# Kernel optimization log

Measured on AMD Instinct MI355X. Metric: run time of the kernel, lower is better.

The kernel has to match this reference:

```python
"""Hybrid streaming-encoder residual block (DEPTH post-norm layers).

Each layer: one combined input projection of the residual stream x whose columns
are partitioned between two parallel head groups (Hymba style):
  group A: HGRN2 gated linear recurrence with state expansion (4 heads, 128x128 state)
  group B: mLSTM matrix memory (4 heads, qk dim 64, v dim 128), stabilised chunkwise form
Head-group outputs are normalised, gated, concatenated and mapped by one output
projection; DeepNorm post-LN residual x <- LN(alpha*x + mixer(x)); then a SwiGLU FFN
with the same DeepNorm post-LN; then a gated per-layer input embedding is added.

Inputs:  x (BATCH, SEQ, D_MODEL) float32, p (DEPTH, BATCH, SEQ, 256) float32, weights.
Output:  (BATCH, SEQ, D_MODEL).
"""
import jax, jax.numpy as jnp
from jax import lax

D_MODEL = 1024
BATCH = 4
SEQ = 8192
DEPTH = 1

CHUNK = 64
PLE_DIM = 256
HG_HEADS = 4
HG_DK = 128
HG_DV = (D_MODEL // 2) // HG_HEADS
HG_WIDTH = HG_HEADS * HG_DV
ML_HEADS = 4
ML_DV = (D_MODEL // 2) // ML_HEADS
ML_DQK = ML_DV // 2
ML_WIDTH = ML_HEADS * ML_DV
MIX_WIDTH = HG_WIDTH + ML_WIDTH
CONV_K = 4
D_FF = ((8 * D_MODEL + 3 * 256 - 1) // (3 * 256)) * 256
ALPHA = float((2 * DEPTH) ** 0.25)
BETA = float((8 * DEPTH) ** -0.25)
LN_EPS = 1e-5
RMS_EPS = 1e-6
ML_I_BIAS = -2.0
ML_F_BIAS_LO = 3.0
ML_F_BIAS_HI = 6.0
PROJ_SIZES = (
    HG_HEADS * HG_DK,
    HG_HEADS * HG_DK,
    HG_WIDTH,
    HG_WIDTH,
    ML_HEADS * ML_DQK,
    ML_HEADS * ML_DQK,
    ML_WIDTH,
    ML_WIDTH,
    ML_HEADS,
    ML_HEADS,
)
PROJ_WIDTH = sum(PROJ_SIZES)


def _split_cols(u):
    idx, acc = [], 0
    for s in PROJ_SIZES[:-1]:
        acc += s
        idx.append(acc)
    return jnp.split(u, idx, axis=-1)


def layer_norm(x, g, b):
    xf = x.astype(jnp.float32)
    mu = jnp.mean(xf, -1, keepdims=True)
    var = jnp.mean(jnp.square(xf - mu), -1, keepdims=True)
    return ((xf - mu) * lax.rsqrt(var + LN_EPS)).astype(x.dtype) * g + b


def head_rms_norm(h, g):
    hf = h.astype(jnp.float32)
    hf = hf * lax.rsqrt(jnp.mean(hf * hf, -1, keepdims=True) + RMS_EPS)
    B, S, H, Dh = h.shape
    return hf.reshape(B, S, H * Dh).astype(g.dtype) * g


def causal_conv(x, w, b):
    S = x.shape[1]
    xp = jnp.pad(x, ((0, 0), (CONV_K - 1, 0), (0, 0)))
    out = xp[:, 0:S] * w[0]
    for k in range(1, CONV_K):
        out = out + xp[:, k:k + S] * w[k]
    return out + b


def to_chunks(t):
    B, S, H, D = t.shape
    return t.reshape(B, S // CHUNK, CHUNK, H, D).transpose(1, 0, 3, 2, 4)


def gate_chunks(t):
    B, S, H = t.shape
    return t.reshape(B, S // CHUNK, CHUNK, H).transpose(1, 0, 3, 2)


def from_chunks(t):
    N, B, H, C, D = t.shape
    return t.transpose(1, 0, 3, 2, 4).reshape(B, N * C, H, D)


def hgrn2_mixer(q, log_f, k, v):
    """HGRN2: S_t = diag(f_t) S_{t-1} + k_t outer v_t (k_t = 1 - f_t); o_t = S_t^T q_t.
    q, log_f, k: [B,S,H,DK]; v: [B,S,H,DV] -> [B,S,H,DV]. Chunkwise, exact."""
    B, S, H, DK = q.shape
    DV = v.shape[-1]
    mask = jnp.tril(jnp.ones((CHUNK, CHUNK), dtype=bool))[:, :, None]

    def step(state, inp):
        q_, g_, k_, v_ = inp
        b = jnp.cumsum(g_, axis=2)
        diff = b[:, :, :, None, :] - b[:, :, None, :, :]
        decay = jnp.exp(jnp.where(mask, diff, -jnp.inf))
        scores = jnp.einsum('bhtd,bhsd,bhtsd->bhts', q_, k_, decay)
        o_intra = jnp.einsum('bhts,bhsv->bhtv', scores, v_)
        o_inter = jnp.einsum('bhtd,bhdv->bhtv', q_ * jnp.exp(b), state)
        b_last = b[:, :, -1:, :]
        k_dec = k_ * jnp.exp(b_last - b)
        new_state = jnp.exp(b_last[:, :, 0, :])[..., None] * state + jnp.einsum('bhsd,bhsv->bhdv', k_dec, v_)
        return new_state, o_intra + o_inter

    state0 = jnp.zeros((B, H, DK, DV), jnp.float32)
    _, o = lax.scan(step, state0, (to_chunks(q), to_chunks(log_f), to_chunks(k), to_chunks(v)))
    return from_chunks(o).astype(v.dtype)


def mlstm_mixer(q, k, v, i_pre, log_f):
    """mLSTM: C_t = f_t C_{t-1} + i_t k_t v_t^T, n_t = f_t n_{t-1} + i_t k_t,
    h_t = (q_t^T C_t) / max(|n_t . q_t|, 1), i_t = exp(i_pre), f_t = sigmoid.
    Stabilised with running max m (state kept scaled by exp(-m)); chunkwise-parallel.
    q,k: [B,S,H,DQK]; v: [B,S,H,DV]; i_pre, log_f: [B,S,H] -> [B,S,H,DV]."""
    B, S, H, DQK = q.shape
    DV = v.shape[-1]
    q = q * (DQK ** -0.5)
    mask = jnp.tril(jnp.ones((CHUNK, CHUNK), dtype=bool))

    def step(carry, inp):
        C_st, n_st, m_st = carry
        q_, k_, v_, ig, lf = inp
        g = jnp.cumsum(lf, axis=-1)
        dmat = g[..., :, None] - g[..., None, :] + ig[..., None, :]
        dmat = jnp.where(mask, dmat, -jnp.inf)
        m_inter = g + m_st[..., None]
        m_t = jnp.maximum(m_inter, jnp.max(dmat, -1))
        w_intra = jnp.exp(dmat - m_t[..., None])
        w_inter = jnp.exp(m_inter - m_t)
        qk = jnp.einsum('bhtd,bhsd->bhts', q_, k_) * w_intra
        num = jnp.einsum('bhts,bhsv->bhtv', qk, v_) + w_inter[..., None] * jnp.einsum('bhtd,bhdv->bhtv', q_, C_st)
        den = jnp.sum(qk, -1) + w_inter * jnp.einsum('bhtd,bhd->bht', q_, n_st)
        h = num / jnp.maximum(jnp.abs(den), jnp.exp(-m_t))[..., None]
        g_last = g[..., -1]
        a = g_last[..., None] - g + ig
        m_new = jnp.maximum(g_last + m_st, jnp.max(a, -1))
        ws = jnp.exp(a - m_new[..., None])
        w_old = jnp.exp(g_last + m_st - m_new)
        C_new = w_old[..., None, None] * C_st + jnp.einsum('bhs,bhsd,bhsv->bhdv', ws, k_, v_)
        n_new = w_old[..., None] * n_st + jnp.einsum('bhs,bhsd->bhd', ws, k_)
        return (C_new, n_new, m_new), h

    carry0 = (jnp.zeros((B, H, DQK, DV), jnp.float32),
              jnp.zeros((B, H, DQK), jnp.float32),
              jnp.zeros((B, H), jnp.float32))
    _, h = lax.scan(step, carry0, (to_chunks(q), to_chunks(k), to_chunks(v),
                                   gate_chunks(i_pre), gate_chunks(log_f)))
    return from_chunks(h).astype(v.dtype)


def setup_inputs(seed: int = 0) -> dict:
    key = jax.random.key(seed)
    ks = jax.random.split(key, 20)
    f32 = jnp.float32
    nrm = lambda k, shape, scale: jax.random.normal(k, shape, f32) * scale
    x = nrm(ks[0], (BATCH, SEQ, D_MODEL), 1.0)
    p = nrm(ks[1], (DEPTH, BATCH, SEQ, PLE_DIM), 1.0)
    w_in = nrm(ks[2], (DEPTH, D_MODEL, PROJ_WIDTH), D_MODEL ** -0.5)
    b_in = nrm(ks[3], (DEPTH, PROJ_WIDTH), 0.02)
    ig_off = PROJ_WIDTH - 2 * ML_HEADS
    fg_off = PROJ_WIDTH - ML_HEADS
    b_in = b_in.at[:, ig_off:fg_off].add(ML_I_BIAS)
    b_in = b_in.at[:, fg_off:].add(jnp.linspace(ML_F_BIAS_LO, ML_F_BIAS_HI, ML_HEADS, dtype=f32))
    hg_lb_logits = nrm(ks[4], (DEPTH + 1, HG_HEADS * HG_DK), 0.5)
    ml_conv_w = nrm(ks[5], (DEPTH, CONV_K, 2 * ML_HEADS * ML_DQK), CONV_K ** -0.5)
    ml_conv_b = nrm(ks[6], (DEPTH, 2 * ML_HEADS * ML_DQK), 0.02)
    hg_norm_g = 1.0 + nrm(ks[7], (DEPTH, HG_WIDTH), 0.02)
    ml_norm_g = 1.0 + nrm(ks[8], (DEPTH, ML_WIDTH), 0.02)
    w_out = nrm(ks[9], (DEPTH, MIX_WIDTH, D_MODEL), BETA * MIX_WIDTH ** -0.5)
    ln1_g = 1.0 + nrm(ks[10], (DEPTH, D_MODEL), 0.02)
    ln1_b = nrm(ks[11], (DEPTH, D_MODEL), 0.02)
    w_ffn_gate = nrm(ks[12], (DEPTH, D_MODEL, D_FF), D_MODEL ** -0.5)
    w_ffn_up = nrm(ks[13], (DEPTH, D_MODEL, D_FF), D_MODEL ** -0.5)
    w_ffn_down = nrm(ks[14], (DEPTH, D_FF, D_MODEL), BETA * D_FF ** -0.5)
    ln2_g = 1.0 + nrm(ks[15], (DEPTH, D_MODEL), 0.02)
    ln2_b = nrm(ks[16], (DEPTH, D_MODEL), 0.02)
    ple_w_proj = nrm(ks[17], (DEPTH, PLE_DIM, D_MODEL), PLE_DIM ** -0.5)
    ple_w_gate = nrm(ks[18], (DEPTH, D_MODEL, D_MODEL), D_MODEL ** -0.5)
    ple_b_gate = nrm(ks[19], (DEPTH, D_MODEL), 0.02)
    return {"x": x, "p": p, "w_in": w_in, "b_in": b_in, "hg_lb_logits": hg_lb_logits,
            "ml_conv_w": ml_conv_w, "ml_conv_b": ml_conv_b, "hg_norm_g": hg_norm_g,
            "ml_norm_g": ml_norm_g, "w_out": w_out, "ln1_g": ln1_g, "ln1_b": ln1_b,
            "w_ffn_gate": w_ffn_gate, "w_ffn_up": w_ffn_up, "w_ffn_down": w_ffn_down,
            "ln2_g": ln2_g, "ln2_b": ln2_b, "ple_w_proj": ple_w_proj,
            "ple_w_gate": ple_w_gate, "ple_b_gate": ple_b_gate}


def reference(x, p, w_in, b_in, hg_lb_logits, ml_conv_w, ml_conv_b, hg_norm_g, ml_norm_g,
              w_out, ln1_g, ln1_b, w_ffn_gate, w_ffn_up, w_ffn_down, ln2_g, ln2_b,
              ple_w_proj, ple_w_gate, ple_b_gate):
    B, S, _ = x.shape
    lower_bounds = jnp.cumsum(jax.nn.softmax(hg_lb_logits.astype(jnp.float32), axis=0), axis=0)
    for i in range(DEPTH):
        u = x @ w_in[i] + b_in[i]
        hq, hf, hv, hgate, mq, mk, mv, mo, mig, mfg = _split_cols(u)

        lb = lower_bounds[i]
        log_f = jnp.logaddexp(jnp.log(lb), jnp.log1p(-lb) + jax.nn.log_sigmoid(hf.astype(jnp.float32)))
        k_hg = -jnp.expm1(log_f)
        o_hg = hgrn2_mixer(jax.nn.silu(hq).reshape(B, S, HG_HEADS, HG_DK),
                           log_f.reshape(B, S, HG_HEADS, HG_DK),
                           k_hg.reshape(B, S, HG_HEADS, HG_DK),
                           hv.reshape(B, S, HG_HEADS, HG_DV))
        o_hg = head_rms_norm(o_hg, hg_norm_g[i]) * jax.nn.silu(hgate)

        qk_c = jax.nn.silu(causal_conv(jnp.concatenate([mq, mk], -1), ml_conv_w[i], ml_conv_b[i]))
        mq_c, mk_c = jnp.split(qk_c, 2, axis=-1)
        h_ml = mlstm_mixer(mq_c.reshape(B, S, ML_HEADS, ML_DQK),
                           mk_c.reshape(B, S, ML_HEADS, ML_DQK),
                           mv.reshape(B, S, ML_HEADS, ML_DV),
                           mig.astype(jnp.float32),
                           jax.nn.log_sigmoid(mfg.astype(jnp.float32)))
        o_ml = head_rms_norm(h_ml, ml_norm_g[i]) * jax.nn.sigmoid(mo)

        mix = jnp.concatenate([o_hg, o_ml], -1) @ w_out[i]
        x = layer_norm(ALPHA * x + mix, ln1_g[i], ln1_b[i])

        ffn = (jax.nn.silu(x @ w_ffn_gate[i]) * (x @ w_ffn_up[i])) @ w_ffn_down[i]
        x = layer_norm(ALPHA * x + ffn, ln2_g[i], ln2_b[i])

        x = x + jax.nn.sigmoid(x @ ple_w_gate[i] + ple_b_gate[i]) * (p[i] @ ple_w_proj[i])
    return x
```

## Files before the change

### kernel.hip

```cpp
#include <hip/hip_runtime.h>
#include <cstdio>
#include <cstdint>


#ifndef MK_N_LAUNCHES
#define MK_N_LAUNCHES 1
#endif

namespace pg8 {
#define PG8_LAS __attribute__((address_space(3)))
typedef unsigned short bf16_t;
typedef short bf16x8 __attribute__((ext_vector_type(8)));
typedef float f32x4 __attribute__((ext_vector_type(4)));
typedef float f32x2 __attribute__((ext_vector_type(2)));
typedef unsigned u32x4 __attribute__((ext_vector_type(4)));
typedef unsigned u32x2 __attribute__((ext_vector_type(2)));
constexpr int BM = 256, BK = 64, HALF = 128, HTB = HALF * BK * 2, STAGE_BYTES = 8 * HTB, NXCD = 8, WGM = 8;

__host__ __device__ __forceinline__ int lds_byte(int r, int c) { const int st = (r >> 4) * 2 + (c >> 5), rr = r & 15, cc = c & 31, ob = rr * 64 + cc * 2; return st * 1024 + (ob ^ (((ob >> 9) & 1) << 5)); }
__host__ __device__ __forceinline__ void stage_rc(int b, int& R, int& C) { const int st = b / 1024, sb = b % 1024, swz = sb ^ (((sb >> 9) & 1) << 5); R = (st >> 1) * 16 + swz / 64; C = (st & 1) * 32 + (swz % 64) / 2; }
__host__ __device__ __forceinline__ int perm32(int rho) { const int n = rho >> 4, i = rho & 15; return 8 * (i >> 2) + 4 * n + (i & 3); }

struct Unit { int pm, pn; };
struct Gemm { const bf16_t* A; const bf16_t* Bt; int M, N, K; };
// ... 269 lines not shown
            __builtin_amdgcn_fence(__ATOMIC_ACQUIRE, "agent");
            asm volatile("s_waitcnt vmcnt(0)" ::: "memory");
        }
    }
    __syncthreads();
}

using pg8::Unit; using pg8::cvt_pk_bf16; using pg8::HALF; using pg8::BM;
#define HF_DPP(x, ctrl) __builtin_bit_cast(float, __builtin_amdgcn_update_dpp(0, __builtin_bit_cast(int, (x)), (ctrl), 0xF, 0xF, true))
struct EpiInProj {
    static constexpr bool PERM = true;
    bf16* U; bf16* EQ; float* ER; float* EL; const float* bias; const float* oml;
    __device__ __forceinline__ void operator()(const f32x4 (&acc)[2][2][4][2], const Unit& u, int wr, int wc, int fr, int fq) const {
        const int row0 = u.pm * BM + wr * 64 + fr, col0 = u.pn * BM + wc * 32 + 8 * fq;
        const int pn = u.pn;
        const int type = (pn < 2) ? 1 : (pn < 4) ? 3 : (pn < 6) ? 0 : (pn < 8) ? 1 : (pn < 12) ? 0 : 2;
        if (type != 3) {
            f32x4 bv[2][2];
#pragma unroll
            for (int bj = 0; bj < 2; ++bj)
#pragma unroll
                for (int n = 0; n < 2; ++n) bv[bj][n] = *(const f32x4*)(bias + col0 + bj * HALF + 4 * n);
            const size_t tbase = (pn < 2) ? UO_Q : (pn < 6) ? UO_V : (pn < 8) ? UO_G : (pn == 8) ? UO_MQ : (pn == 9) ? UO_MK : (pn < 12) ? UO_MV : UO_MO;
            const bool narrow = (pn == 8) || (pn == 9);
            const int hpair = narrow ? 0 : 2 * (pn & 1);
            bf16* dst[2];
#pragma unroll
            for (int bj = 0; bj < 2; ++bj) { const int head = narrow ? (2 * bj + (wc >> 1)) : (hpair + bj); const int colh = narrow ? ((wc & 1) * 32 + 8 * fq) : (wc * 32 + 8 * fq);
                dst[bj] = (bf16*)((char*)U + tbase) + (size_t)head * M * (narrow ? 64 : 128) + colh; }
            const int W = narrow ? 64 : 128;
#pragma unroll
            for (int ai = 0; ai < 2; ++ai)
#pragma unroll
                for (int m = 0; m < 4; ++m) { const size_t row = (size_t)(row0 + ai * HALF + m * 16);
#pragma unroll
                    for (int bj = 0; bj < 2; ++bj) { f32x4 v0 = acc[ai][bj][m][0] + bv[bj][0], v1 = acc[ai][bj][m][1] + bv[bj][1];
                        if (type == 1) {
#pragma unroll
                            for (int j = 0; j < 4; ++j) { v0[j] = fsilu(v0[j]); v1[j] = fsilu(v1[j]); }
                        } else if (type == 2) {
#pragma unroll
                            for (int j = 0; j < 4; ++j) { v0[j] = fsigmoid(v0[j]); v1[j] = fsigmoid(v1[j]); }
                        }
                        pg8::u32x4 w; w.x = cvt_pk_bf16(v0[0], v0[1]); w.y = cvt_pk_bf16(v0[2], v0[3]); w.z = cvt_pk_bf16(v1[0], v1[1]); w.w = cvt_pk_bf16(v1[2], v1[3]);
                        *(pg8::u32x4*)(dst[bj] + row * W) = w; } }
        } else {
            const int cb = col0 - C_HF;
#pragma unroll
            for (int ai = 0; ai < 2; ++ai) { const int cidx = u.pm * 4 + ai * 2 + wr;
#pragma unroll
                for (int bj = 0; bj < 2; ++bj)
#pragma unroll
                    for (int n = 0; n < 2; ++n) { const size_t hoff = ((size_t)(2 * (pn - 2) + bj) * M + (size_t)(row0 + ai * HALF)) * 128 + wc * 32 + 8 * fq + 4 * n;
                        hf_block(acc[ai][bj][0][n], acc[ai][bj][1][n], acc[ai][bj][2][n], acc[ai][bj][3][n], cb + bj * HALF + 4 * n, EQ + hoff, (bf16*)((char*)U + UO_K) + hoff, cidx, fr); } }
        }
    }
    static __device__ __forceinline__ float hf_total(float scanv) {
        float o = scanv - HF_DPP(scanv, 0x111);
        o += HF_DPP(o, 0x128); o += HF_DPP(o, 0x124); o += HF_DPP(o, 0x122); o += HF_DPP(o, 0x121); return o; }
    __device__ __forceinline__ void hf_block(const f32x4& a0, const f32x4& a1, const f32x4& a2, const f32x4& a3, int c, bf16* eqp, bf16* ukp, int cidx, int fr) const {
        const f32x4 bv = *(const f32x4*)(bias + C_HF + c), ov = *(const f32x4*)(oml + c);
        f32x4 k0, k1, k2, k3, l0, l1, l2, l3;
#define HF_SCAN { x += HF_DPP(x, 0x111); x += HF_DPP(x, 0x112); x += HF_DPP(x, 0x114); x += HF_DPP(x, 0x118); }
#define HF_BC(v) hf_total(v)
#define HF_ONE(A, KK, LL) _Pragma("unroll") for (int j = 0; j < 4; ++j) { const float k = ov[j] * fsigmoid(-(A[j] + bv[j])); KK[j] = k; float x = __logf(1.0f - k); \
            HF_SCAN LL[j] = x; }
        HF_ONE(a0, k0, l0) __builtin_amdgcn_sched_barrier(0); HF_ONE(a1, k1, l1) __builtin_amdgcn_sched_barrier(0); HF_ONE(a2, k2, l2) __builtin_amdgcn_sched_barrier(0); HF_ONE(a3, k3, l3) __builtin_amdgcn_sched_barrier(0);
#undef HF_ONE
        f32x4 t0, t1, t2, t3;
#pragma unroll
        for (int j = 0; j < 4; ++j) { t0[j] = HF_BC(l0[j]); t1[j] = HF_BC(l1[j]); t2[j] = HF_BC(l2[j]); t3[j] = HF_BC(l3[j]); }
        const f32x4 r = t0 + t1, bl = r + t2 + t3;
        const f32x4 b0 = l0, b1 = l1 + t0, b2 = l2 + r, b3 = l3 + r + t2;
#define HF_ST(B, KK, M) { f32x4 e, kt; _Pragma("unroll") for (int j = 0; j < 4; ++j) { e[j] = __expf(B[j] - r[j]); kt[j] = KK[j] * __expf(r[j] - B[j]); } \
            pg8::u32x2 we, wk; we.x = cvt_pk_bf16(e[0], e[1]); we.y = cvt_pk_bf16(e[2], e[3]); wk.x = cvt_pk_bf16(kt[0], kt[1]); wk.y = cvt_pk_bf16(kt[2], kt[3]); \
            *(pg8::u32x2*)(eqp + (size_t)(M) * 16 * 128) = we; *(pg8::u32x2*)(ukp + (size_t)(M) * 16 * 128) = wk; }
        HF_ST(b0, k0, 0) __builtin_amdgcn_sched_barrier(0); HF_ST(b1, k1, 1) __builtin_amdgcn_sched_barrier(0); HF_ST(b2, k2, 2) __builtin_amdgcn_sched_barrier(0); HF_ST(b3, k3, 3) __builtin_amdgcn_sched_barrier(0);
#undef HF_ST
        if (fr == 0) { f32x4 er, el;
#pragma unroll
            for (int j = 0; j < 4; ++j) { er[j] = __expf(r[j]); el[j] = __expf(bl[j] - r[j]); }
            *(f32x4*)(ER + (size_t)cidx * 512 + c) = er; *(f32x4*)(EL + (size_t)cidx * 512 + c) = el; }
    }
};
struct EpiOutProj {
    static constexpr bool PERM = true;
    const bf16* X; bf16* YB; float* ST;
    __device__ __forceinline__ void operator()(const f32x4 (&acc)[2][2][4][2], const Unit& u, int wr, int wc, int fr, int fq) const {
        const int row0 = u.pm * BM + wr * 64 + fr, col0 = u.pn * BM + wc * 32 + 8 * fq;
#pragma unroll
        for (int ai = 0; ai < 2; ++ai) {
            pg8::u32x4 xw[4][2];
// ... 132 lines not shown
    const int kb = item / nblk, nb = item % nblk, k0 = 64 * kb, n0 = 32 * nb;
#pragma unroll 8
    for (int i = 0; i < 32; ++i) { const int kk = 2 * i + (lane >> 5); scr[kk * 33 + (lane & 31)] = W[(size_t)(k0 + kk) * ldw + n0 + (lane & 31)]; }
    LDS_WAIT(); asm volatile("" ::: "memory");
    const int c = lane & 7;
    float gs[8], bs[8];
#pragma unroll
    for (int e = 0; e < 8; ++e) { gs[e] = gk ? gk[k0 + 8 * c + e] : 1.0f; bs[e] = bk ? bk[k0 + 8 * c + e] : 0.0f; }
#pragma unroll
    for (int j = 0; j < 4; ++j) { const int n = (lane >> 3) + 8 * j; const LAS float* s = scr + (8 * c) * 33 + n;
        float w[8]; float sb = 0.f;
#pragma unroll
        for (int e = 0; e < 8; ++e) { const float raw = s[e * 33]; sb += bs[e] * raw; w[e] = raw * gs[e]; }
        v4u o; o.x = pk2(w[0], w[1]); o.y = pk2(w[2], w[3]); o.z = pk2(w[4], w[5]); o.w = pk2(w[6], w[7]);
        const int ng = n0 + n;
        const int row = (MAP == 0) ? ng : ((ng >> 7) * 256 + (ng & 127) + (MAP == 2 ? 128 : 0));
        *(GAS v4u*)(WT + (size_t)row * K + k0 + 8 * c) = o;
        if (cs) {
            float sc = (bflo(o.x) + bfhi(o.x)) + (bflo(o.y) + bfhi(o.y)) + (bflo(o.z) + bfhi(o.z)) + (bflo(o.w) + bfhi(o.w));
            sc += __shfl_xor(sc, 1); sc += __shfl_xor(sc, 2); sc += __shfl_xor(sc, 4);
            sb += __shfl_xor(sb, 1); sb += __shfl_xor(sb, 2); sb += __shfl_xor(sb, 4);
            if (c == 0) { atomicAdd(cs + row, sc); atomicAdd(bw + row, sb); }
        } }
    LDS_WAIT(); asm volatile("" ::: "memory");
}

struct Args { const float* in[20]; float* out; unsigned char* ws; int ph_lo, ph_hi, flags, pad; };

__device__ __forceinline__ void p0_prologue(const Frame& F, const Args& a) {
    unsigned char* ws = a.ws;
    LAS float* scr = (LAS float*)(F.lds + RING_OFF + F.wave * 16384);
    const int gw = F.vcu * NWAVES + F.wave, NGW = F.G * NWAVES;
    const float* w_in = a.in[2]; const float* w_out = a.in[9]; const float* wg = a.in[12]; const float* wu = a.in[13]; const float* wd = a.in[14]; const float* wpp = a.in[17]; const float* wpg = a.in[18];
    const float* ln1_g = a.in[10]; const float* ln1_b = a.in[11]; const float* ln2_g = a.in[15]; const float* ln2_b = a.in[16];
    float* cs_gu = (float*)(ws + WS_CTL + CTL_CS_GU); float* bw_gu = (float*)(ws + WS_CTL + CTL_BW_GU); float* cs_pg = (float*)(ws + WS_CTL + CTL_CS_PG); float* bw_pg = (float*)(ws + WS_CTL + CTL_BW_PG);
    constexpr int I_IN = (D / 64) * (NIN / 32), I_OUT = (D / 64) * (D / 32), I_G = (D / 64) * (FF / 32), I_DN = (FF / 64) * (D / 32), I_PG = I_OUT, I_PP = (PLE / 64) * (D / 32);
    constexpr int NITEMS = I_IN + I_OUT + 2 * I_G + I_DN + I_PG + I_PP;
    for (int it = gw; it < NITEMS; it += NGW) {
        int r = it;
        if (r < I_IN) { p0_transpose_item<0>(w_in, D, PROJW, NIN / 32, (bf16*)(ws + WS_WIN), nullptr, nullptr, nullptr, nullptr, scr, r, F.lane); continue; } r -= I_IN;
        if (r < I_OUT) { p0_transpose_item<0>(w_out, D, D, D / 32, (bf16*)(ws + WS_WOUT), nullptr, nullptr, nullptr, nullptr, scr, r, F.lane); continue; } r -= I_OUT;
        if (r < I_G) { p0_transpose_item<1>(wg, D, FF, FF / 32, (bf16*)(ws + WS_WGU), ln1_g, ln1_b, cs_gu, bw_gu, scr, r, F.lane); continue; } r -= I_G;
        if (r < I_G) { p0_transpose_item<2>(wu, D, FF, FF / 32, (bf16*)(ws + WS_WGU), ln1_g, ln1_b, cs_gu, bw_gu, scr, r, F.lane); continue; } r -= I_G;
        if (r < I_DN) { p0_transpose_item<0>(wd, FF, D, D / 32, (bf16*)(ws + WS_WDN), nullptr, nullptr, nullptr, nullptr, scr, r, F.lane); continue; } r -= I_DN;
        if (r < I_PG) { p0_transpose_item<0>(wpg, D, D, D / 32, (bf16*)(ws + WS_WPG), ln2_g, ln2_b, cs_pg, bw_pg, scr, r, F.lane); continue; } r -= I_PG;
        p0_transpose_item<0>(wpp, PLE, D, D / 32, (bf16*)(ws + WS_WPP), nullptr, nullptr, nullptr, nullptr, scr, r, F.lane);
    }
    if (gw == 0) { const float* lg = a.in[4]; float* oml = (float*)(ws + WS_OML);
        for (int c = F.lane; c < 512; c += 64) { const float l0 = lg[c], l1 = lg[512 + c]; const float mx = fmaxf(l0, l1); const float e0 = __expf(l0 - mx), e1 = __expf(l1 - mx); oml[c] = e1 / (e0 + e1); } }
    {
        const float* x = a.in[0]; const float* p = a.in[1]; const float* b_in = a.in[3];
        bf16* XB = (bf16*)(ws + WS_XB); bf16* PB = (bf16*)(ws + WS_PB); float* GATES = (float*)(ws + WS_GATES);
        f32x4 wl[2][8][2];
#pragma unroll
        for (int j = 0; j < 2; ++j)
// ... 80 lines not shown
    switch (w) {
        case 0: x_tile<NKS>(L, I, lane, 0, 0); x_tile<NKS>(L, I, lane, 2, 3); break;
        case 1: x_tile<NKS>(L, I, lane, 0, 1); x_tile<NKS>(L, I, lane, 3, 3); break;
        case 2: x_tile<NKS>(L, I, lane, 1, 1); break;
        case 3: x_tile<NKS>(L, I, lane, 0, 2); break;
        case 4: x_tile<NKS>(L, I, lane, 1, 2); break;
        case 5: x_tile<NKS>(L, I, lane, 2, 2); break;
        case 6: x_tile<NKS>(L, I, lane, 0, 3); break;
        default: x_tile<NKS>(L, I, lane, 1, 3); break;
    }
}
__device__ __forceinline__ void x_zero(LAS unsigned char* L, int tid) {
    if (tid < 128) { const int which = tid >> 6, e = tid & 63, t = (which ? 32 : 0) + (e >> 2), s = (which ? 48 : 16) + 4 * (e & 3);
        v2u z; z.x = 0u; z.y = 0u; *(LAS v2u*)(L + L_XT + t * XT_STRIDE + s * 2) = z; }
}
__device__ __forceinline__ void out_pack(v2u (&ow)[4], const f32x4 (&O)[4], const float (&scale)[4], const f32x4& gn, const v2u (&gw)[4]) {
#pragma unroll
    for (int tb = 0; tb < 4; ++tb) { const float r = scale[tb];
        ow[tb].x = cvt_pk_bf16(O[tb][0] * r * gn[0] * bflo(gw[tb].x), O[tb][1] * r * gn[1] * bfhi(gw[tb].x)); ow[tb].y = cvt_pk_bf16(O[tb][2] * r * gn[2] * bflo(gw[tb].y), O[tb][3] * r * gn[3] * bfhi(gw[tb].y)); }
}
__device__ __forceinline__ void out_flush(bf16* orow, const v2u (&ow)[4]) {
#pragma unroll
    for (int tb = 0; tb < 4; ++tb) *(GAS v2u*)(orow + (size_t)(16 * tb) * D) = ow[tb];
}
#define MX_BAR() do { asm volatile("s_waitcnt lgkmcnt(0)" ::: "memory"); __builtin_amdgcn_s_barrier(); asm volatile("" ::: "memory"); } while (0)
constexpr int L_ERL = 144384;
constexpr int L_CW = 146432;
constexpr int L_GT = 148992;
constexpr int L_DEN = 153344;
constexpr int L_NST = 153856;

template <bool FULL>
__device__ __forceinline__ void hg_unit(const Frame& F, const Args& a, int uid) {
    unsigned char* ws = a.ws; LAS unsigned char* L = F.lds;
    const int tid = F.tid, w = F.wave;
    const int b = uid / (4 * NSC), h = (uid / NSC) & 3, sc = uid % NSC;
    const size_t row0 = (size_t)b * SEQ + (size_t)sc * (64 * NCH);
    const bf16* UQ = (const bf16*)(ws + WS_U + UO_Q) + (size_t)h * M * 128; const bf16* UK = (const bf16*)(ws + WS_U + UO_K) + (size_t)h * M * 128;
    const bf16* UV = (const bf16*)(ws + WS_U + UO_V) + (size_t)h * M * 128; const bf16* UG = (const bf16*)(ws + WS_U + UO_G) + (size_t)h * M * 128; const bf16* EQ = (const bf16*)(ws + WS_LOGF) + (size_t)h * M * 128;
    const float* ER = (const float*)(ws + WS_ER); const float* EL = (const float*)(ws + WS_EL);
    float* SST = (float*)(ws + (FULL ? WS_HGI : WS_HGS)) + (size_t)uid * 16384;
    bf16* OB = (bf16*)a.out;
    const int prow0 = tid >> 4, pch = tid & 15, prow1 = prow0 + 32;
    v4u rk[2], rv[2], rq[2], re[2], rg[2]; float rer = 0.f;
#define HG_LOAD(c) do { const size_t rowc_ = row0 + 64 * (c); \
        _Pragma("unroll") for (int i2 = 0; i2 < 2; ++i2) { const size_t eo = (rowc_ + (i2 ? prow1 : prow0)) * 128 + 8 * pch; \
            rk[i2] = *(const GAS v4u*)(UK + eo); rv[i2] = *(const GAS v4u*)(UV + eo); \
            if (FULL) { rq[i2] = *(const GAS v4u*)(UQ + eo); re[i2] = *(const GAS v4u*)(EQ + eo); rg[i2] = *(const GAS v4u*)(UG + eo); } } \
        if (tid < 256) rer = ((tid < 128) ? ER : EL)[(rowc_ >> 6) * 512 + h * 128 + (tid & 127)]; } while (0)
    HG_LOAD(0);
    f32x4 S[8];
    { const int lane = F.lane;
#pragma unroll
      for (int db = 0; db < 8; ++db) S[db] = FULL ? *(const f32x4*)(SST + ((w * 8 + db) * 64 + lane) * 4) : (f32x4){0.f, 0.f, 0.f, 0.f}; }
    f32x4 gn = {0.f, 0.f, 0.f, 0.f};
    if (FULL) { gn = *(const f32x4*)(a.in[7] + h * 128 + 16 * w + 4 * (F.lane >> 4)); x_zero(L, tid); }
    asm volatile("" : "+v"(gn));
#define HG_WRITE(P) do { LAS unsigned char* I_ = L + (P) * L_IMG; \
        _Pragma("unroll") for (int i2 = 0; i2 < 2; ++i2) { const unsigned o = off_b(i2 ? prow1 : prow0, pch); \
            *(LAS v4u*)(I_ + L_KT + o) = rk[i2]; *(LAS v4u*)(I_ + L_V + o) = rv[i2]; \
            if (FULL) { *(LAS v4u*)(I_ + L_G + o) = rg[i2]; const v4u q = rq[i2], e = re[i2]; \
                v4u qt; qt.x = cvt_pk_bf16(bflo(q.x) * bflo(e.x), bfhi(q.x) * bfhi(e.x)); qt.y = cvt_pk_bf16(bflo(q.y) * bflo(e.y), bfhi(q.y) * bfhi(e.y)); \
                qt.z = cvt_pk_bf16(bflo(q.z) * bflo(e.z), bfhi(q.z) * bfhi(e.z)); qt.w = cvt_pk_bf16(bflo(q.w) * bflo(e.w), bfhi(q.w) * bfhi(e.w)); \
                *(LAS v4u*)(I_ + L_QT + o) = qt; } } \
        if (tid < 256) *(LAS float*)(L + L_ERL + (P) * 1024 + tid * 4) = rer; } while (0)
    HG_WRITE(0); HG_LOAD(1);
    v2u ow[4] = {{0u, 0u}, {0u, 0u}, {0u, 0u}, {0u, 0u}};
    MX_BAR();
    for (int c = 0; c < NCH; ++c) {
        const size_t rowc = row0 + 64 * c; const int p = c & 1;
        int lane = F.lane; asm volatile("" : "+v"(lane));
        const int g = lane >> 4, l15 = lane & 15;
        LAS unsigned char* I = L + p * L_IMG; LAS unsigned char* E = L + L_ERL + p * 1024;
        __builtin_amdgcn_sched_barrier(0);
        if (c < NCH - 1) { HG_WRITE(p ^ 1); if (c < NCH - 2) HG_LOAD(c + 2); }
        if (FULL && c > 0) out_flush(OB + (rowc - 64 + l15) * D + h * 128 + 16 * w + 4 * g, ow);
        __builtin_amdgcn_sched_barrier(0);
        if (FULL) x_all<4>(L, I, lane, w);
#pragma unroll
        for (int db = 0; db < 8; ++db) S[db] *= *(const LAS f32x4*)(E + (16 * db + 4 * g) * 4);
        s16x4 vlo[2], vhi[2];
#pragma unroll
        for (int ks = 0; ks < 2; ++ks) { vlo[ks] = ldtr(I + L_V, tr_addr16(lane, w, ks, 0)); vhi[ks] = ldtr(I + L_V, tr_addr16(lane, w, ks, 1)); }
        f32x4 O[4];
        if (FULL) {
#pragma unroll
            for (int tb = 0; tb < 4; ++tb) O[tb] = (f32x4){0.f, 0.f, 0.f, 0.f};
#pragma unroll
            for (int ks = 0; ks < 4; ++ks) { const bf16x8 sa = pack8(S[2 * ks], S[2 * ks + 1]);
#pragma unroll
                for (int tb = 0; tb < 4; ++tb) O[tb] = MX_MFMA(sa, cat(ld64(I + L_QT, perm_addr16(lane, tb, ks, 0)), ld64(I + L_QT, perm_addr16(lane, tb, ks, 1))), O[tb]); }
        }
#pragma unroll
// ... 10 lines not shown
            for (int tb = 0; tb < 4; ++tb)
#pragma unroll
                for (int ks = 0; ks < 2; ++ks) if (ks <= (tb >> 1))
                    O[tb] = MX_MFMA(cat(vlo[ks], vhi[ks]), *(const LAS bf16x8*)(L + L_XT + (16 * tb + l15) * XT_STRIDE + (32 * ks + 8 * g) * 2), O[tb]);
#pragma unroll
            for (int tb = 0; tb < 4; ++tb) { float ss = (O[tb][0] * O[tb][0] + O[tb][1] * O[tb][1]) + (O[tb][2] * O[tb][2] + O[tb][3] * O[tb][3]);
                ss += __shfl_xor(ss, 16); ss += __shfl_xor(ss, 32);
                if (g == 0) *(LAS float*)(L + L_PART + (p * 512 + w * 64 + 16 * tb + l15) * 4) = ss; }
            MX_BAR();
            float scale[4];
#pragma unroll
            for (int tb = 0; tb < 4; ++tb) { float tot = 0.f;
#pragma unroll
                for (int ww = 0; ww < 8; ++ww) tot += *(const LAS float*)(L + L_PART + (p * 512 + ww * 64 + 16 * tb + l15) * 4);
                scale[tb] = rsqrtf(tot * (1.0f / 128.0f) + RMS_EPS); }
            out_pack(ow, O, scale, gn, gw);
        }
    }
#undef HG_WRITE
    if (FULL) out_flush(OB + (row0 + 64 * (NCH - 1) + (F.lane & 15)) * D + h * 128 + 16 * w + 4 * (F.lane >> 4), ow);
#undef HG_LOAD
    if (!FULL) {
        const int lane = F.lane;
#pragma unroll
        for (int db = 0; db < 8; ++db) *(f32x4*)(SST + ((w * 8 + db) * 64 + lane) * 4) = S[db];
        if (tid < 128) { float pr = 1.f;
            for (int c = 0; c < NCH; ++c) { const size_t cidx = (row0 >> 6) + c; pr *= ER[cidx * 512 + h * 128 + tid] * EL[cidx * 512 + h * 128 + tid]; }
            ((float*)(ws + WS_ASC))[(size_t)uid * 128 + tid] = pr; }
    }
    MX_BAR();
}

template <bool FULL>
__device__ __forceinline__ void ml_unit(const Frame& F, const Args& a, int uid) {
    unsigned char* ws = a.ws; LAS unsigned char* L = F.lds;
// ... 58 lines not shown
            kacc0[0] += wk0[0] * bflo(xk[k].x); kacc0[1] += wk0[1] * bfhi(xk[k].x); kacc0[2] += wk0[2] * bflo(xk[k].y); kacc0[3] += wk0[3] * bfhi(xk[k].y); \
            kacc1[0] += wk1[0] * bflo(xk[k].z); kacc1[1] += wk1[1] * bfhi(xk[k].z); kacc1[2] += wk1[2] * bflo(xk[k].w); kacc1[3] += wk1[3] * bfhi(xk[k].w); } \
          const float scl = GT[(CC) * 128 + crow]; \
          _Pragma("unroll") for (int e = 0; e < 4; ++e) { kacc0[e] = fsilu(kacc0[e]) * scl; kacc1[e] = fsilu(kacc1[e]) * scl; } \
          *(LAS bf16x8*)(I_ + L_KT + o) = pack8(kacc0, kacc1); } \
        __builtin_amdgcn_sched_barrier(0); \
        if (FULL) { f32x4 qacc0 = *(const LAS f32x4*)(cq + 512), qacc1 = *(const LAS f32x4*)(cq + 516); \
          _Pragma("unroll") for (int k = 0; k < 4; ++k) { const f32x4 wq0 = *(const LAS f32x4*)(cq + 128 * k), wq1 = *(const LAS f32x4*)(cq + 128 * k + 4); \
            qacc0[0] += wq0[0] * bflo(xq[k].x); qacc0[1] += wq0[1] * bfhi(xq[k].x); qacc0[2] += wq0[2] * bflo(xq[k].y); qacc0[3] += wq0[3] * bfhi(xq[k].y); \
            qacc1[0] += wq1[0] * bflo(xq[k].z); qacc1[1] += wq1[1] * bfhi(xq[k].z); qacc1[2] += wq1[2] * bflo(xq[k].w); qacc1[3] += wq1[3] * bfhi(xq[k].w); } \
          _Pragma("unroll") for (int e = 0; e < 4; ++e) { qacc0[e] = fsilu(qacc0[e]) * 0.125f; qacc1[e] = fsilu(qacc1[e]) * 0.125f; } \
          *(LAS bf16x8*)(I_ + L_QT + o) = pack8(qacc0, qacc1); } \
        __builtin_amdgcn_sched_barrier(0); \
        _Pragma("unroll") for (int i2 = 0; i2 < 2; ++i2) { const unsigned o2 = off_b(i2 ? prow1 : prow0, pch); *(LAS v4u*)(I_ + L_V + o2) = rv[i2]; if (FULL) *(LAS v4u*)(I_ + L_G + o2) = rg[i2]; } } while (0)
    ML_WRITE(0, 0); ML_LOAD(1);
    v2u ow[4] = {{0u, 0u}, {0u, 0u}, {0u, 0u}, {0u, 0u}};
    MX_BAR();
    for (int c = 0; c < NCH; ++c) {
        const size_t rowc = row0 + 64 * c; const int p = c & 1;
        int lane = F.lane; asm volatile("" : "+v"(lane));
        const int g = lane >> 4, l15 = lane & 15;
        LAS unsigned char* I = L + p * L_IMG;
        const float wv = GT[NCH * 128 + 4 * c];
        __builtin_amdgcn_sched_barrier(0);
        if (c < NCH - 1) { ML_WRITE(p ^ 1, c + 1); if (c < NCH - 2) ML_LOAD(c + 2); }
        if (FULL && c > 0) out_flush(OB + (rowc - 64 + l15) * D + 512 + h * 128 + 16 * w + 4 * g, ow);
        __builtin_amdgcn_sched_barrier(0);
        if (FULL) x_all<2>(L, I, lane, w);
#pragma unroll
        for (int db = 0; db < 4; ++db) S[db] *= wv;
        s16x4 vlo[2], vhi[2];
#pragma unroll
        for (int ks = 0; ks < 2; ++ks) { vlo[ks] = ldtr(I + L_V, tr_addr16(lane, w, ks, 0)); vhi[ks] = ldtr(I + L_V, tr_addr16(lane, w, ks, 1)); }
        __builtin_amdgcn_sched_barrier(0);
        f32x4 O[4];
        if (FULL) {
#pragma unroll
            for (int tb = 0; tb < 4; ++tb) O[tb] = (f32x4){0.f, 0.f, 0.f, 0.f};
#pragma unroll
            for (int ks = 0; ks < 2; ++ks) { const bf16x8 sa = pack8(S[2 * ks], S[2 * ks + 1]);
#pragma unroll
                for (int tb = 0; tb < 4; ++tb) O[tb] = MX_MFMA(sa, cat(ld64(I + L_QT, perm_addr16(lane, tb, ks, 0)), ld64(I + L_QT, perm_addr16(lane, tb, ks, 1))), O[tb]); }
        }
// ... 29 lines not shown
                    const v4u qv = *(const LAS v4u*)(I + L_QT + off_b(lane, ch)); const LAS float* nn = NST + p * 64 + 8 * ch;
                    qn += bflo(qv.x) * nn[0] + bfhi(qv.x) * nn[1] + bflo(qv.y) * nn[2] + bfhi(qv.y) * nn[3] + bflo(qv.z) * nn[4] + bfhi(qv.z) * nn[5] + bflo(qv.w) * nn[6] + bfhi(qv.w) * nn[7]; }
                DEN[p * 64 + lane] = sx + wv * qn; }
#pragma unroll
            for (int tb = 0; tb < 4; ++tb) { float ss = (O[tb][0] * O[tb][0] + O[tb][1] * O[tb][1]) + (O[tb][2] * O[tb][2] + O[tb][3] * O[tb][3]);
                ss += __shfl_xor(ss, 16); ss += __shfl_xor(ss, 32);
                if (g == 0) *(LAS float*)(L + L_PART + (p * 512 + w * 64 + 16 * tb + l15) * 4) = ss; }
            MX_BAR();
            float scale[4];
#pragma unroll
            for (int tb = 0; tb < 4; ++tb) { const int t = 16 * tb + l15; float tot = 0.f;
#pragma unroll
                for (int ww = 0; ww < 8; ++ww) tot += *(const LAS float*)(L + L_PART + (p * 512 + ww * 64 + t) * 4);
                const float dd = fmaxf(fabsf(DEN[p * 64 + t]), GT[c * 128 + 64 + t]);
                scale[tb] = rsqrtf(tot * (1.0f / 128.0f) + RMS_EPS * dd * dd); }
            out_pack(ow, O, scale, gn, gw);
        }
    }
#undef ML_WRITE
    if (FULL) out_flush(OB + (row0 + 64 * (NCH - 1) + (F.lane & 15)) * D + 512 + h * 128 + 16 * w + 4 * (F.lane >> 4), ow);
#undef ML_LOAD
    if (!FULL) {
        const int lane = F.lane;
#pragma unroll
        for (int db = 0; db < 4; ++db) *(f32x4*)(SST + ((w * 4 + db) * 64 + lane) * 4) = S[db];
        if (tid < 64) MLN[tid] = NST[tid];
        if (tid == 0) { MLS[0] = GT[NCH * 132 + 1]; MLS[1] = GT[NCH * 132]; }
    }
    MX_BAR();
}

template <bool FULL>
__device__ __forceinline__ void mixer_pass(const Frame& F, const Args& a) {
    if (F.vcu & 1) {
        for (int u = F.vcu; u < NUNIT; u += F.G) ml_unit<FULL>(F, a, u);
// ... 131 lines not shown
```

Baseline: 1.167 ms.

## Fuse HGRN q-scaling into in-proj epilogue via interleaved q/f weight columns

Reorders the input-projection weight columns so each 256-wide tile holds a head's q and forget-gate columns together. The epilogue can then apply silu(q) and multiply by the decay factor in place, writing the pre-scaled q directly. This drops the separate EQ tensor, its global load and the per-element multiply in the HGRN mixer's LDS write. It also replaces the deferred out_pack/out_flush output buffering with immediate stores and moves x_all earlier in the chunk loop. The cost is more epilogue work and register pressure per tile, and the stores are no longer deferred to overlap with compute.

```diff
diff --git a/kernel.hip b/kernel.hip
--- a/kernel.hip
+++ b/kernel.hip
@@ -307,14 +307,14 @@
     __device__ __forceinline__ void operator()(const f32x4 (&acc)[2][2][4][2], const Unit& u, int wr, int wc, int fr, int fq) const {
         const int row0 = u.pm * BM + wr * 64 + fr, col0 = u.pn * BM + wc * 32 + 8 * fq;
         const int pn = u.pn;
-        const int type = (pn < 2) ? 1 : (pn < 4) ? 3 : (pn < 6) ? 0 : (pn < 8) ? 1 : (pn < 12) ? 0 : 2;
+        const int type = (pn < 4) ? 3 : (pn < 6) ? 0 : (pn < 8) ? 1 : (pn < 12) ? 0 : 2;
         if (type != 3) {
             f32x4 bv[2][2];
 #pragma unroll
             for (int bj = 0; bj < 2; ++bj)
 #pragma unroll
                 for (int n = 0; n < 2; ++n) bv[bj][n] = *(const f32x4*)(bias + col0 + bj * HALF + 4 * n);
-            const size_t tbase = (pn < 2) ? UO_Q : (pn < 6) ? UO_V : (pn < 8) ? UO_G : (pn == 8) ? UO_MQ : (pn == 9) ? UO_MK : (pn < 12) ? UO_MV : UO_MO;
+            const size_t tbase = (pn < 6) ? UO_V : (pn < 8) ? UO_G : (pn == 8) ? UO_MQ : (pn == 9) ? UO_MK : (pn < 12) ? UO_MV : UO_MO;
             const bool narrow = (pn == 8) || (pn == 9);
             const int hpair = narrow ? 0 : 2 * (pn & 1);
             bf16* dst[2];
@@ -338,21 +338,20 @@
                         pg8::u32x4 w; w.x = cvt_pk_bf16(v0[0], v0[1]); w.y = cvt_pk_bf16(v0[2], v0[3]); w.z = cvt_pk_bf16(v1[0], v1[1]); w.w = cvt_pk_bf16(v1[2], v1[3]);
                         *(pg8::u32x4*)(dst[bj] + row * W) = w; } }
         } else {
-            const int cb = col0 - C_HF;
+            const int ch = wc * 32 + 8 * fq;
 #pragma unroll
             for (int ai = 0; ai < 2; ++ai) { const int cidx = u.pm * 4 + ai * 2 + wr;
 #pragma unroll
-                for (int bj = 0; bj < 2; ++bj)
-#pragma unroll
-                    for (int n = 0; n < 2; ++n) { const size_t hoff = ((size_t)(2 * (pn - 2) + bj) * M + (size_t)(row0 + ai * HALF)) * 128 + wc * 32 + 8 * fq + 4 * n;
-                        hf_block(acc[ai][bj][0][n], acc[ai][bj][1][n], acc[ai][bj][2][n], acc[ai][bj][3][n], cb + bj * HALF + 4 * n, EQ + hoff, (bf16*)((char*)U + UO_K) + hoff, cidx, fr); } }
+                for (int n = 0; n < 2; ++n) { const size_t hoff = ((size_t)pn * M + (size_t)(row0 + ai * HALF)) * 128 + ch + 4 * n;
+                    hf_block(acc[ai][1][0][n], acc[ai][1][1][n], acc[ai][1][2][n], acc[ai][1][3][n], acc[ai][0][0][n], acc[ai][0][1][n], acc[ai][0][2][n], acc[ai][0][3][n],
+                             pn * 128 + ch + 4 * n, (bf16*)((char*)U + UO_Q) + hoff, (bf16*)((char*)U + UO_K) + hoff, cidx, fr); } }
         }
     }
     static __device__ __forceinline__ float hf_total(float scanv) {
         float o = scanv - HF_DPP(scanv, 0x111);
         o += HF_DPP(o, 0x128); o += HF_DPP(o, 0x124); o += HF_DPP(o, 0x122); o += HF_DPP(o, 0x121); return o; }
-    __device__ __forceinline__ void hf_block(const f32x4& a0, const f32x4& a1, const f32x4& a2, const f32x4& a3, int c, bf16* eqp, bf16* ukp, int cidx, int fr) const {
-        const f32x4 bv = *(const f32x4*)(bias + C_HF + c), ov = *(const f32x4*)(oml + c);
+    __device__ __forceinline__ void hf_block(const f32x4& a0, const f32x4& a1, const f32x4& a2, const f32x4& a3, const f32x4& q0, const f32x4& q1, const f32x4& q2, const f32x4& q3, int c, bf16* uqp, bf16* ukp, int cidx, int fr) const {
+        const f32x4 bv = *(const f32x4*)(bias + C_HF + c), ov = *(const f32x4*)(oml + c), bq = *(const f32x4*)(bias + C_HQ + c);
         f32x4 k0, k1, k2, k3, l0, l1, l2, l3;
 #define HF_SCAN { x += HF_DPP(x, 0x111); x += HF_DPP(x, 0x112); x += HF_DPP(x, 0x114); x += HF_DPP(x, 0x118); }
 #define HF_BC(v) hf_total(v)
@@ -365,10 +364,10 @@
         for (int j = 0; j < 4; ++j) { t0[j] = HF_BC(l0[j]); t1[j] = HF_BC(l1[j]); t2[j] = HF_BC(l2[j]); t3[j] = HF_BC(l3[j]); }
         const f32x4 r = t0 + t1, bl = r + t2 + t3;
         const f32x4 b0 = l0, b1 = l1 + t0, b2 = l2 + r, b3 = l3 + r + t2;
-#define HF_ST(B, KK, M) { f32x4 e, kt; _Pragma("unroll") for (int j = 0; j < 4; ++j) { e[j] = __expf(B[j] - r[j]); kt[j] = KK[j] * __expf(r[j] - B[j]); } \
+#define HF_ST(B, KK, QQ, M) { f32x4 e, kt; _Pragma("unroll") for (int j = 0; j < 4; ++j) { e[j] = fsilu(QQ[j] + bq[j]) * __expf(B[j] - r[j]); kt[j] = KK[j] * __expf(r[j] - B[j]); } \
             pg8::u32x2 we, wk; we.x = cvt_pk_bf16(e[0], e[1]); we.y = cvt_pk_bf16(e[2], e[3]); wk.x = cvt_pk_bf16(kt[0], kt[1]); wk.y = cvt_pk_bf16(kt[2], kt[3]); \
-            *(pg8::u32x2*)(eqp + (size_t)(M) * 16 * 128) = we; *(pg8::u32x2*)(ukp + (size_t)(M) * 16 * 128) = wk; }
-        HF_ST(b0, k0, 0) __builtin_amdgcn_sched_barrier(0); HF_ST(b1, k1, 1) __builtin_amdgcn_sched_barrier(0); HF_ST(b2, k2, 2) __builtin_amdgcn_sched_barrier(0); HF_ST(b3, k3, 3) __builtin_amdgcn_sched_barrier(0);
+            *(pg8::u32x2*)(uqp + (size_t)(M) * 16 * 128) = we; *(pg8::u32x2*)(ukp + (size_t)(M) * 16 * 128) = wk; }
+        HF_ST(b0, k0, q0, 0) __builtin_amdgcn_sched_barrier(0); HF_ST(b1, k1, q1, 1) __builtin_amdgcn_sched_barrier(0); HF_ST(b2, k2, q2, 2) __builtin_amdgcn_sched_barrier(0); HF_ST(b3, k3, q3, 3) __builtin_amdgcn_sched_barrier(0);
 #undef HF_ST
         if (fr == 0) { f32x4 er, el;
 #pragma unroll
@@ -531,7 +530,8 @@
         for (int e = 0; e < 8; ++e) { const float raw = s[e * 33]; sb += bs[e] * raw; w[e] = raw * gs[e]; }
         v4u o; o.x = pk2(w[0], w[1]); o.y = pk2(w[2], w[3]); o.z = pk2(w[4], w[5]); o.w = pk2(w[6], w[7]);
         const int ng = n0 + n;
-        const int row = (MAP == 0) ? ng : ((ng >> 7) * 256 + (ng & 127) + (MAP == 2 ? 128 : 0));
+        const int row = (MAP == 0) ? ng : (MAP == 3) ? ((ng < 512) ? ((ng >> 7) * 256 + (ng & 127)) : (ng < 1024) ? (((ng - 512) >> 7) * 256 + 128 + (ng & 127)) : ng)
+                                     : ((ng >> 7) * 256 + (ng & 127) + (MAP == 2 ? 128 : 0));
         *(GAS v4u*)(WT + (size_t)row * K + k0 + 8 * c) = o;
         if (cs) {
             float sc = (bflo(o.x) + bfhi(o.x)) + (bflo(o.y) + bfhi(o.y)) + (bflo(o.z) + bfhi(o.z)) + (bflo(o.w) + bfhi(o.w));
@@ -555,7 +555,7 @@
     constexpr int NITEMS = I_IN + I_OUT + 2 * I_G + I_DN + I_PG + I_PP;
     for (int it = gw; it < NITEMS; it += NGW) {
         int r = it;
-        if (r < I_IN) { p0_transpose_item<0>(w_in, D, PROJW, NIN / 32, (bf16*)(ws + WS_WIN), nullptr, nullptr, nullptr, nullptr, scr, r, F.lane); continue; } r -= I_IN;
+        if (r < I_IN) { p0_transpose_item<3>(w_in, D, PROJW, NIN / 32, (bf16*)(ws + WS_WIN), nullptr, nullptr, nullptr, nullptr, scr, r, F.lane); continue; } r -= I_IN;
         if (r < I_OUT) { p0_transpose_item<0>(w_out, D, D, D / 32, (bf16*)(ws + WS_WOUT), nullptr, nullptr, nullptr, nullptr, scr, r, F.lane); continue; } r -= I_OUT;
         if (r < I_G) { p0_transpose_item<1>(wg, D, FF, FF / 32, (bf16*)(ws + WS_WGU), ln1_g, ln1_b, cs_gu, bw_gu, scr, r, F.lane); continue; } r -= I_G;
         if (r < I_G) { p0_transpose_item<2>(wu, D, FF, FF / 32, (bf16*)(ws + WS_WGU), ln1_g, ln1_b, cs_gu, bw_gu, scr, r, F.lane); continue; } r -= I_G;
@@ -666,14 +666,11 @@
     if (tid < 128) { const int which = tid >> 6, e = tid & 63, t = (which ? 32 : 0) + (e >> 2), s = (which ? 48 : 16) + 4 * (e & 3);
         v2u z; z.x = 0u; z.y = 0u; *(LAS v2u*)(L + L_XT + t * XT_STRIDE + s * 2) = z; }
 }
-__device__ __forceinline__ void out_pack(v2u (&ow)[4], const f32x4 (&O)[4], const float (&scale)[4], const f32x4& gn, const v2u (&gw)[4]) {
+__device__ __forceinline__ void out_store(bf16* orow, const f32x4 (&O)[4], const float (&scale)[4], const f32x4& gn, const v2u (&gw)[4]) {
 #pragma unroll
     for (int tb = 0; tb < 4; ++tb) { const float r = scale[tb];
-        ow[tb].x = cvt_pk_bf16(O[tb][0] * r * gn[0] * bflo(gw[tb].x), O[tb][1] * r * gn[1] * bfhi(gw[tb].x)); ow[tb].y = cvt_pk_bf16(O[tb][2] * r * gn[2] * bflo(gw[tb].y), O[tb][3] * r * gn[3] * bfhi(gw[tb].y)); }
-}
-__device__ __forceinline__ void out_flush(bf16* orow, const v2u (&ow)[4]) {
-#pragma unroll
-    for (int tb = 0; tb < 4; ++tb) *(GAS v2u*)(orow + (size_t)(16 * tb) * D) = ow[tb];
+        v2u ww; ww.x = cvt_pk_bf16(O[tb][0] * r * gn[0] * bflo(gw[tb].x), O[tb][1] * r * gn[1] * bfhi(gw[tb].x)); ww.y = cvt_pk_bf16(O[tb][2] * r * gn[2] * bflo(gw[tb].y), O[tb][3] * r * gn[3] * bfhi(gw[tb].y));
+        *(GAS v2u*)(orow + (size_t)(16 * tb) * D) = ww; }
 }
 #define MX_BAR() do { asm volatile("s_waitcnt lgkmcnt(0)" ::: "memory"); __builtin_amdgcn_s_barrier(); asm volatile("" ::: "memory"); } while (0)
 constexpr int L_ERL = 144384;
@@ -694,11 +691,11 @@
     float* SST = (float*)(ws + (FULL ? WS_HGI : WS_HGS)) + (size_t)uid * 16384;
     bf16* OB = (bf16*)a.out;
     const int prow0 = tid >> 4, pch = tid & 15, prow1 = prow0 + 32;
-    v4u rk[2], rv[2], rq[2], re[2], rg[2]; float rer = 0.f;
+    v4u rk[2], rv[2], rq[2], rg[2]; float rer = 0.f;
 #define HG_LOAD(c) do { const size_t rowc_ = row0 + 64 * (c); \
         _Pragma("unroll") for (int i2 = 0; i2 < 2; ++i2) { const size_t eo = (rowc_ + (i2 ? prow1 : prow0)) * 128 + 8 * pch; \
             rk[i2] = *(const GAS v4u*)(UK + eo); rv[i2] = *(const GAS v4u*)(UV + eo); \
-            if (FULL) { rq[i2] = *(const GAS v4u*)(UQ + eo); re[i2] = *(const GAS v4u*)(EQ + eo); rg[i2] = *(const GAS v4u*)(UG + eo); } } \
+            if (FULL) { rq[i2] = *(const GAS v4u*)(UQ + eo); rg[i2] = *(const GAS v4u*)(UG + eo); } } \
         if (tid < 256) rer = ((tid < 128) ? ER : EL)[(rowc_ >> 6) * 512 + h * 128 + (tid & 127)]; } while (0)
     HG_LOAD(0);
     f32x4 S[8];
@@ -711,24 +708,19 @@
 #define HG_WRITE(P) do { LAS unsigned char* I_ = L + (P) * L_IMG; \
         _Pragma("unroll") for (int i2 = 0; i2 < 2; ++i2) { const unsigned o = off_b(i2 ? prow1 : prow0, pch); \
             *(LAS v4u*)(I_ + L_KT + o) = rk[i2]; *(LAS v4u*)(I_ + L_V + o) = rv[i2]; \
-            if (FULL) { *(LAS v4u*)(I_ + L_G + o) = rg[i2]; const v4u q = rq[i2], e = re[i2]; \
-                v4u qt; qt.x = cvt_pk_bf16(bflo(q.x) * bflo(e.x), bfhi(q.x) * bfhi(e.x)); qt.y = cvt_pk_bf16(bflo(q.y) * bflo(e.y), bfhi(q.y) * bfhi(e.y)); \
-                qt.z = cvt_pk_bf16(bflo(q.z) * bflo(e.z), bfhi(q.z) * bfhi(e.z)); qt.w = cvt_pk_bf16(bflo(q.w) * bflo(e.w), bfhi(q.w) * bfhi(e.w)); \
-                *(LAS v4u*)(I_ + L_QT + o) = qt; } } \
+            if (FULL) { *(LAS v4u*)(I_ + L_G + o) = rg[i2]; *(LAS v4u*)(I_ + L_QT + o) = rq[i2]; } } \
         if (tid < 256) *(LAS float*)(L + L_ERL + (P) * 1024 + tid * 4) = rer; } while (0)
     HG_WRITE(0); HG_LOAD(1);
-    v2u ow[4] = {{0u, 0u}, {0u, 0u}, {0u, 0u}, {0u, 0u}};
     MX_BAR();
     for (int c = 0; c < NCH; ++c) {
         const size_t rowc = row0 + 64 * c; const int p = c & 1;
         int lane = F.lane; asm volatile("" : "+v"(lane));
         const int g = lane >> 4, l15 = lane & 15;
         LAS unsigned char* I = L + p * L_IMG; LAS unsigned char* E = L + L_ERL + p * 1024;
+        if (FULL) x_all<4>(L, I, lane, w);
         __builtin_amdgcn_sched_barrier(0);
         if (c < NCH - 1) { HG_WRITE(p ^ 1); if (c < NCH - 2) HG_LOAD(c + 2); }
-        if (FULL && c > 0) out_flush(OB + (rowc - 64 + l15) * D + h * 128 + 16 * w + 4 * g, ow);
         __builtin_amdgcn_sched_barrier(0);
-        if (FULL) x_all<4>(L, I, lane, w);
 #pragma unroll
         for (int db = 0; db < 8; ++db) S[db] *= *(const LAS f32x4*)(E + (16 * db + 4 * g) * 4);
         s16x4 vlo[2], vhi[2];
@@ -769,11 +761,10 @@
 #pragma unroll
                 for (int ww = 0; ww < 8; ++ww) tot += *(const LAS float*)(L + L_PART + (p * 512 + ww * 64 + 16 * tb + l15) * 4);
                 scale[tb] = rsqrtf(tot * (1.0f / 128.0f) + RMS_EPS); }
-            out_pack(ow, O, scale, gn, gw);
+            out_store(OB + (rowc + l15) * D + h * 128 + 16 * w + 4 * g, O, scale, gn, gw);
         }
     }
 #undef HG_WRITE
-    if (FULL) out_flush(OB + (row0 + 64 * (NCH - 1) + (F.lane & 15)) * D + h * 128 + 16 * w + 4 * (F.lane >> 4), ow);
 #undef HG_LOAD
     if (!FULL) {
         const int lane = F.lane;
@@ -862,7 +853,6 @@
         __builtin_amdgcn_sched_barrier(0); \
         _Pragma("unroll") for (int i2 = 0; i2 < 2; ++i2) { const unsigned o2 = off_b(i2 ? prow1 : prow0, pch); *(LAS v4u*)(I_ + L_V + o2) = rv[i2]; if (FULL) *(LAS v4u*)(I_ + L_G + o2) = rg[i2]; } } while (0)
     ML_WRITE(0, 0); ML_LOAD(1);
-    v2u ow[4] = {{0u, 0u}, {0u, 0u}, {0u, 0u}, {0u, 0u}};
     MX_BAR();
     for (int c = 0; c < NCH; ++c) {
         const size_t rowc = row0 + 64 * c; const int p = c & 1;
@@ -870,11 +860,10 @@
         const int g = lane >> 4, l15 = lane & 15;
         LAS unsigned char* I = L + p * L_IMG;
         const float wv = GT[NCH * 128 + 4 * c];
+        if (FULL) x_all<2>(L, I, lane, w);
         __builtin_amdgcn_sched_barrier(0);
         if (c < NCH - 1) { ML_WRITE(p ^ 1, c + 1); if (c < NCH - 2) ML_LOAD(c + 2); }
-        if (FULL && c > 0) out_flush(OB + (rowc - 64 + l15) * D + 512 + h * 128 + 16 * w + 4 * g, ow);
         __builtin_amdgcn_sched_barrier(0);
-        if (FULL) x_all<2>(L, I, lane, w);
 #pragma unroll
         for (int db = 0; db < 4; ++db) S[db] *= wv;
         s16x4 vlo[2], vhi[2];
@@ -934,11 +923,10 @@
                 for (int ww = 0; ww < 8; ++ww) tot += *(const LAS float*)(L + L_PART + (p * 512 + ww * 64 + t) * 4);
                 const float dd = fmaxf(fabsf(DEN[p * 64 + t]), GT[c * 128 + 64 + t]);
                 scale[tb] = rsqrtf(tot * (1.0f / 128.0f) + RMS_EPS * dd * dd); }
-            out_pack(ow, O, scale, gn, gw);
+            out_store(OB + (rowc + l15) * D + 512 + h * 128 + 16 * w + 4 * g, O, scale, gn, gw);
         }
     }
 #undef ML_WRITE
-    if (FULL) out_flush(OB + (row0 + 64 * (NCH - 1) + (F.lane & 15)) * D + 512 + h * 128 + 16 * w + 4 * (F.lane >> 4), ow);
 #undef ML_LOAD
     if (!FULL) {
         const int lane = F.lane;
```

After: 1.145 ms. Within noise of the previous version (-1.8%).
